# Optimization experiments

Measured on AMD Instinct MI355X. Metric: run time of the kernel, lower is better.

## Reference

```python
import jax
import jax.numpy as jnp
from jax import lax

D_MODEL = 1024
BATCH = 16
SEQ = 256
DEPTH = 2
DEC_BATCH = 8
DEC_SEQ = 1024
PAST_LEN = 256

GRID_W = 64
NORM_EPS = 1e-6
D_FF = 4 * D_MODEL
N_EVEN = (DEPTH + 1) // 2
N_ODD = DEPTH // 2

HEAD_DIM = 64
A_HEADS = 8
A_KV_HEADS = 2
A_WIDTH = A_HEADS * HEAD_DIM
A_KV_WIDTH = A_KV_HEADS * HEAD_DIM
Q_BLOCK = 128
ROPE_THETA = 10000.0
ATTN_SCALE = HEAD_DIM ** -0.5

B_HEADS = 8
B_DK = 64
B_DV = 64
B_FDIM = B_HEADS * B_DK
B_VDIM = B_HEADS * B_DV
B_CHUNK = 64

AB_SIZES = (A_WIDTH, A_KV_WIDTH, A_KV_WIDTH, B_FDIM, B_FDIM, B_FDIM, B_VDIM, B_VDIM)
AB_IN = A_WIDTH + 2 * A_KV_WIDTH + 3 * B_FDIM + 2 * B_VDIM
AB_OUT = A_WIDTH + B_VDIM

C_N = 64
C_HEADS = D_MODEL // C_N
DECAY_LORA = 64
AAA_LORA = 64
GATE_LORA = 128
LN_X_EPS = 64e-5


def rms_norm(x, w):
    xf = x.astype(jnp.float32)
    y = xf * lax.rsqrt(jnp.mean(xf * xf, axis=-1, keepdims=True) + NORM_EPS)
    return (y * w.astype(jnp.float32)).astype(x.dtype)


def adaln_vectors(cvec, w, b):
    m = jax.nn.silu(cvec) @ w + b
    return jnp.split(m[:, None, :], 6, axis=-1)


def modulate(h, shift, scale):
    return h * (1 + scale) + shift


def axial_rope_tables(n_tok):
    rows = n_tok // GRID_W
    row = jnp.repeat(jnp.arange(rows), GRID_W).astype(jnp.float32)
    col = jnp.tile(jnp.arange(GRID_W), rows).astype(jnp.float32)
    ax = HEAD_DIM // 2
    inv = ROPE_THETA ** (-jnp.arange(0, ax, 2, dtype=jnp.float32) / ax)
    ang = jnp.concatenate([row[:, None] * inv, col[:, None] * inv], axis=-1)
    return jnp.cos(ang), jnp.sin(ang)


def apply_rope(x, cos, sin):
    xf = x.astype(jnp.float32).reshape(x.shape[:-1] + (HEAD_DIM // 2, 2))
    x0, x1 = xf[..., 0], xf[..., 1]
    c = cos[None, :, None, :]
    s = sin[None, :, None, :]
    out = jnp.stack([x0 * c - x1 * s, x0 * s + x1 * c], axis=-1).reshape(x.shape)
    return out.astype(x.dtype)


def block_attention(q, k, v):
    bsz, n_q, n_h, hd = q.shape
    n_kv = k.shape[2]
    grp = n_h // n_kv
    n_blk = n_q // Q_BLOCK
    qb = jnp.moveaxis(q.reshape(bsz, n_blk, Q_BLOCK, n_kv, grp, hd), 1, 0)

    def one_block(q_blk):
        s = jnp.einsum('bqkgd,btkd->bkgqt', q_blk, k, preferred_element_type=jnp.float32) * ATTN_SCALE
        p = jax.nn.softmax(s, axis=-1).astype(v.dtype)
        return jnp.einsum('bkgqt,btkd->bqkgd', p, v)

    out = lax.map(one_block, qb)
    return jnp.moveaxis(out, 0, 1).reshape(bsz, n_q, n_h * hd)


def gla_chunkwise(q, log_f, k, v, s0):
    bsz, n_tok, n_h, dk = q.shape
    dv = v.shape[-1]
    n_c = n_tok // B_CHUNK
    q, log_f, k = (t.reshape(bsz, n_c, B_CHUNK, n_h, dk) for t in (q, log_f, k))
    v = v.reshape(bsz, n_c, B_CHUNK, n_h, dv)
    b = jnp.cumsum(log_f, axis=2)
    b_end = b[:, :, -1]
    q_dec = q * jnp.exp(b)
    k_inv = k * jnp.exp(-b)
    mask = jnp.tril(jnp.ones((B_CHUNK, B_CHUNK), dtype=bool))
    att = jnp.where(mask, jnp.einsum('bnchk,bnshk->bnhcs', q_dec, k_inv), 0.0)
    o_intra = jnp.einsum('bnhcs,bnshv->bnchv', att, v)
    k_end = k * jnp.exp(b_end[:, :, None] - b)
    ds = jnp.einsum('bnchk,bnchv->bnhkv', k_end, v)
    decay = jnp.exp(b_end)

    def step(s, inp):
        dec, d = inp
        return dec[..., None] * s + d, s

    s_final, s_start = lax.scan(step, s0.astype(jnp.float32), (jnp.moveaxis(decay, 1, 0), jnp.moveaxis(ds, 1, 0)))
    s_start = jnp.moveaxis(s_start, 0, 1)
    o_inter = jnp.einsum('bnchk,bnhkv->bnchv', q_dec, s_start)
    return (o_intra + o_inter).reshape(bsz, n_tok, n_h, dv), s_final


def even_mixer(h, w_in, w_out, q_norm, k_norm, lb, g_norm, ctx):
    bsz, n_tok, _ = h.shape
    offs = []
    acc = 0
    for size in AB_SIZES[:-1]:
        acc += size
        offs.append(acc)
    qa, ka, va, qb, fa, fb, vb, gb = jnp.split(h @ w_in, offs, axis=-1)
    qa = rms_norm(qa.reshape(bsz, n_tok, A_HEADS, HEAD_DIM), q_norm)
    ka = rms_norm(ka.reshape(bsz, n_tok, A_KV_HEADS, HEAD_DIM), k_norm)
    va = va.reshape(bsz, n_tok, A_KV_HEADS, HEAD_DIM)
    if ctx is None:
        keys, vals = ka, va
        s0_f = jnp.zeros((bsz, B_HEADS, B_DK, B_DV), jnp.float32)
        s0_b = s0_f
    else:
        ctx_k, ctx_v, s0_f, s0_b = ctx
        cos, sin = axial_rope_tables(n_tok)
        qa = apply_rope(qa, cos, sin)
        keys = jnp.concatenate([apply_rope(ka, cos, sin), ctx_k.astype(ka.dtype)], axis=1)
        vals = jnp.concatenate([va, ctx_v.astype(va.dtype)], axis=1)
    oa = block_attention(qa, keys, vals)
    lb = lb.reshape(B_HEADS, B_DK)

    def heads_b(t, d):
        return t.astype(jnp.float32).reshape(bsz, n_tok, B_HEADS, d)

    q = jax.nn.silu(heads_b(qb, B_DK))
    v = heads_b(vb, B_DV)
    f_f = lb + (1 - lb) * jax.nn.sigmoid(heads_b(fa, B_DK))
    f_b = lb + (1 - lb) * jax.nn.sigmoid(heads_b(fb, B_DK))
    o_f, s_f = gla_chunkwise(q, jnp.log(f_f), 1 - f_f, v, s0_f)
    o_b, s_b = gla_chunkwise(q[:, ::-1], jnp.log(f_b)[:, ::-1], (1 - f_b)[:, ::-1], v[:, ::-1], s0_b)
    o = rms_norm(o_f + o_b[:, ::-1], g_norm) * jax.nn.silu(heads_b(gb, B_DV))
    ob = o.reshape(bsz, n_tok, B_VDIM).astype(h.dtype)
    y = jnp.concatenate([oa, ob], axis=-1) @ w_out
    return y, (ka, va, s_f, s_b)


def token_shift(x):
    half = x.shape[-1] // 2
    xp = jnp.pad(x, ((0, 0), (1, 1), (0, 0)))
    shifted = jnp.concatenate([xp[:, :-2, :half], xp[:, 2:, half:]], axis=-1)
    return shifted - x


def rwkv7_scan(r, w, k, v, kk, a, s0):
    def step(s, inp):
        r_t, w_t, k_t, v_t, kk_t, a_t = inp
        sa = jnp.einsum('bhvk,bhk->bhv', s, -kk_t)
        s = s * w_t[:, :, None, :] + sa[..., None] * (kk_t * a_t)[:, :, None, :] + v_t[..., None] * k_t[:, :, None, :]
        return s, jnp.einsum('bhvk,bhk->bhv', s, r_t)

    xs = tuple(jnp.moveaxis(t, 1, 0) for t in (r, w, k, v, kk, a))
    s_fin, ys = lax.scan(step, s0.astype(jnp.float32), xs)
    return jnp.moveaxis(ys, 0, 1), s_fin


def odd_mixer(h, mix, wr, wk, wv, wo, w0, w1, w2, a0, a1, a2, g1, g2, k_k, k_a, r_k, ln_w, ln_b, ctx):
    bsz, n_tok, _ = h.shape

    def heads(t):
        return t.astype(jnp.float32).reshape(bsz, n_tok, C_HEADS, C_N)

    xx = token_shift(h)
    xr, xw, xk, xv, xa, xg = [h + xx * mix[i] for i in range(6)]
    r = heads(xr @ wr)
    k = heads(xk @ wk)
    v = heads(xv @ wv)
    g = jax.nn.sigmoid(xg @ g1) @ g2
    kk = k * k_k.astype(jnp.float32).reshape(C_HEADS, C_N)
    kk = kk * lax.rsqrt(jnp.maximum(jnp.sum(kk * kk, axis=-1, keepdims=True), 1e-24))
    k_a_h = k_a.astype(jnp.float32).reshape(C_HEADS, C_N)
    r_k_f = r_k.astype(jnp.float32)
    if ctx is None:
        s0_f = jnp.zeros((bsz, C_HEADS, C_N, C_N), jnp.float32)
        s0_b = s0_f
    else:
        s0_f, s0_b = ctx

    def direction(d, s0):
        w_log = -jax.nn.softplus(-(w0[d] + jnp.tanh(xw @ w1[d]) @ w2[d]).astype(jnp.float32)) - 0.5
        decay = heads(jnp.exp(-jnp.exp(w_log)))
        a = heads(jax.nn.sigmoid((a0[d] + (xa @ a1[d]) @ a2[d]).astype(jnp.float32)))
        kd = k * (1 + (a - 1) * k_a_h)
        seq = (r, decay, kd, v, kk, a)
        if d == 1:
            seq = tuple(t[:, ::-1] for t in seq)
        y, s_fin = rwkv7_scan(*seq, s0)
        if d == 1:
            y = y[:, ::-1]
        bonus = jnp.sum(r * kd * r_k_f, axis=-1, keepdims=True) * v
        return y, bonus, s_fin

    y_f, bonus_f, s_f = direction(0, s0_f)
    y_b, bonus_b, s_b = direction(1, s0_b)
    y = y_f + y_b
    mu = jnp.mean(y, axis=-1, keepdims=True)
    var = jnp.mean(jnp.square(y - mu), axis=-1, keepdims=True)
    yn = ((y - mu) * lax.rsqrt(var + LN_X_EPS)).reshape(bsz, n_tok, D_MODEL) * ln_w + ln_b
    out = (yn + (bonus_f + bonus_b).reshape(bsz, n_tok, D_MODEL)) * g
    return out.astype(h.dtype) @ wo, (s_f, s_b)


def sq_relu_mlp(h, w1, w2):
    return jnp.square(jax.nn.relu(h @ w1)) @ w2


def run_trunk(x, cvec, W, lb_all, cache):
    attn_k, attn_v, hg_f, hg_b, rw_f, rw_b = [], [], [], [], [], []
    for l in range(DEPTH):
        j = l // 2
        sh1, sc1, gt1, sh2, sc2, gt2 = adaln_vectors(cvec, W['ada_w'][l], W['ada_b'][l])
        h = modulate(rms_norm(x, W['norm1_w'][l]), sh1, sc1)
        if l % 2 == 0:
            ctx = None if cache is None else (cache['attn_k'][:, j], cache['attn_v'][:, j], cache['hgrn_fwd'][:, j], cache['hgrn_bwd'][:, j])
            y, (k_c, v_c, s_f, s_b) = even_mixer(h, W['ab_w_in'][j], W['ab_w_out'][j], W['attn_q_norm'][j], W['attn_k_norm'][j], lb_all[j], W['hgrn_g_norm'][j], ctx)
            attn_k.append(k_c)
            attn_v.append(v_c)
            hg_f.append(s_f)
            hg_b.append(s_b)
# ... rest of the reference not shown
```

## Files before the change

kernel.hip:

```cpp
#include <hip/hip_runtime.h>
#include <hip/hip_cooperative_groups.h>
#include <stdint.h>
#include <string.h>
#include <stdio.h>
namespace cg = cooperative_groups;

typedef unsigned short bf16_t;
typedef short bf16x8 __attribute__((ext_vector_type(8)));
typedef float f32x4 __attribute__((ext_vector_type(4)));
typedef float f32x16 __attribute__((ext_vector_type(16)));
typedef float f32x2 __attribute__((ext_vector_type(2)));

#define NT 256
#define NTOK 12288
#define NP 4096
#define NPHASES 18
#ifndef ONLY_PHASE
#define ONLY_PHASE -1
#endif

struct TJob { const float* src; bf16_t* dst; int K, N, tile0, pad; };

struct Params {
  const float *x_prompt, *x_sample, *cache_k, *cache_v, *hg_f0, *hg_b0, *rw_f0, *rw_b0, *c, *c_ctx;
  const float *ada_w, *ada_b, *norm1_w, *norm2_w, *q_norm, *k_norm, *hgrn_lb, *g_norm;
  const float *mix, *w0, *a0, *k_k, *k_a, *r_k, *ln_w, *ln_b;
  float *X, *out_k, *out_v, *out_hf, *out_hb, *out_rf, *out_rb;
  bf16_t *w_in_t, *w_out_t, *wr_t, *wk_t, *wv_t, *wo_t, *w1cat_t, *a1cat_t, *g1_t, *w2_t, *a2_t, *g2_t, *mlp1_t, *mlp2_t;
  float* MOD;
  bf16_t* H;
  bf16_t *Qbuf, *Kp, *Ks, *Vtp, *Vts, *HG, *AO, *U;
  float *OF, *OB;
  bf16_t *R, *Kx, *Vx, *LW, *LA, *LG, *E0, *E1, *A0, *A1, *ZO;
  float* BS;
  unsigned* bar;
  TJob jobs[20];
  int njobs, ntiles;
};

typedef float f32x2c __attribute__((ext_vector_type(2)));
typedef __bf16 bf16v2 __attribute__((ext_vector_type(2)));
__device__ __forceinline__ unsigned pk_bf16(float lo, float hi) { f32x2c v = {lo, hi}; bf16v2 b = __builtin_convertvector(v, bf16v2); return __builtin_bit_cast(unsigned, b); }
__device__ __forceinline__ bf16_t f2bf(float v) { return (bf16_t)(pk_bf16(v, 0.f) & 0xffffu); }
__device__ __forceinline__ float bf2f(bf16_t v) { return __uint_as_float(((unsigned)v) << 16); }
__device__ __forceinline__ float bflo(unsigned u) { return __uint_as_float(u << 16); }
__device__ __forceinline__ float bfhi(unsigned u) { return __uint_as_float(u & 0xffff0000u); }
__device__ __forceinline__ float sigmoidf_(float x) { return __builtin_amdgcn_rcpf(1.f + __expf(-x)); }
__device__ __forceinline__ float siluf_(float x) { return x * __builtin_amdgcn_rcpf(1.f + __expf(-x)); }
__device__ __forceinline__ float wave_sum(float v) {
#pragma unroll
  for (int o = 32; o >= 1; o >>= 1) v += __shfl_xor(v, o);
  return v;
}
__device__ __forceinline__ float quad_sum(float v) {
  v += __int_as_float(__builtin_amdgcn_update_dpp(0, __float_as_int(v), 0xB1, 0xF, 0xF, true));
  v += __int_as_float(__builtin_amdgcn_update_dpp(0, __float_as_int(v), 0x4E, 0xF, 0xF, true));
  return v;
}
__device__ __forceinline__ float oct_sum(float v) {
  v += __int_as_float(__builtin_amdgcn_update_dpp(0, __float_as_int(v), 0xB1, 0xF, 0xF, true));
  v += __int_as_float(__builtin_amdgcn_update_dpp(0, __float_as_int(v), 0x4E, 0xF, 0xF, true));
  v += __int_as_float(__builtin_amdgcn_update_dpp(0, __float_as_int(v), 0x141, 0xF, 0xF, true));
  return v;
}
__device__ __forceinline__ float hex_sum(float v) {
  v = oct_sum(v);
  v += __int_as_float(__builtin_amdgcn_update_dpp(0, __float_as_int(v), 0x140, 0xF, 0xF, true));
  return v;
}
__device__ __forceinline__ int mod_index(int row) { return row < NP ? 0 : 1 + ((row - NP) >> 10); }

__device__ __forceinline__ void ada_item(const Params& p, int it, char* smem) {
  const int tid = threadIdx.x;
  float* sil = (float*)smem;
  for (int i = tid; i < 9 * 1024; i += NT) {
    int n = i >> 10, k = i & 1023;
    float cv = n == 0 ? p.c_ctx[k] : p.c[(n - 1) * 1024 + k];
    sil[i] = siluf_(cv);
  }
  __syncthreads();
  const int gcol = it * 64, l = gcol / 6144, j = gcol % 6144;
  const int c4 = tid & 15, ks = tid >> 4;
  const float* wp = p.ada_w + (size_t)l * 1024 * 6144 + (size_t)(ks * 64) * 6144 + j + c4 * 4;
  float acc[9][4];
#pragma unroll
  for (int n = 0; n < 9; ++n) { acc[n][0] = 0.f; acc[n][1] = 0.f; acc[n][2] = 0.f; acc[n][3] = 0.f; }
#pragma unroll 4
  for (int k = 0; k < 64; ++k) {
    const float4 w = *(const float4*)(wp + (size_t)k * 6144);
#pragma unroll
    for (int n = 0; n < 9; ++n) {
      const float s = sil[n * 1024 + ks * 64 + k];
      acc[n][0] += s * w.x; acc[n][1] += s * w.y; acc[n][2] += s * w.z; acc[n][3] += s * w.w;
    }
  }
  __syncthreads();
  float* red = (float*)smem;
#pragma unroll
  for (int n = 0; n < 9; ++n)
#pragma unroll
    for (int q = 0; q < 4; ++q) red[(ks * 9 + n) * 64 + c4 * 4 + q] = acc[n][q];
  __syncthreads();
  for (int o = tid; o < 576; o += NT) {
    const int n = o >> 6, cc = o & 63;
    float s = 0.f;
#pragma unroll
    for (int k2 = 0; k2 < 16; ++k2) s += red[(k2 * 9 + n) * 64 + cc];
    s += p.ada_b[l * 6144 + j + cc];
    p.MOD[(size_t)(l * 9 + n) * 6144 + j + cc] = s;
  }
}

__device__ __forceinline__ void transpose_item(const Params& p, int tix, char* smem) {
  const int tid = threadIdx.x;
  int j = 0;
  while (j + 1 < p.njobs && tix >= p.jobs[j + 1].tile0) ++j;
  const float* src = p.jobs[j].src; bf16_t* dst = p.jobs[j].dst;
  const int K = p.jobs[j].K, N = p.jobs[j].N, lt = tix - p.jobs[j].tile0;
  const int ntn = N >> 6, tk = lt / ntn, tn = lt % ntn;
  float* tile = (float*)smem;
#pragma unroll
  for (int i = 0; i < 4; ++i) {
    const int r = (tid >> 4) + 16 * i, c4 = tid & 15;
    const float4 v = *(const float4*)(src + (size_t)(tk * 64 + r) * N + tn * 64 + c4 * 4);
    float* t = tile + r * 65 + c4 * 4;
    t[0] = v.x; t[1] = v.y; t[2] = v.z; t[3] = v.w;
  }
  __syncthreads();
  const int n = tid >> 2, kc = (tid & 3) * 16;
  unsigned w[8];
#pragma unroll
  for (int i = 0; i < 8; ++i) w[i] = pk_bf16(tile[(kc + 2 * i) * 65 + n], tile[(kc + 2 * i + 1) * 65 + n]);
  uint4* d = (uint4*)(dst + (size_t)(tn * 64 + n) * K + tk * 64 + kc);
  d[0] = make_uint4(w[0], w[1], w[2], w[3]);
  d[1] = make_uint4(w[4], w[5], w[6], w[7]);
}

__device__ __forceinline__ void cache_item(const Params& p, int ci) {
  const int tid = threadIdx.x;
  const int base = (ci & 31) * 8192;
  for (int e = tid; e < 8192; e += NT) {
    const int idx = base + e;
    const int d = idx & 63, kvh = (idx >> 6) & 1, pp = (idx >> 7) & 255, b = idx >> 15;
    if (ci < 32) p.Ks[((size_t)(b * 2 + kvh) * 1280 + 1024 + pp) * 64 + d] = f2bf(p.cache_k[idx]);
    else p.Vts[((size_t)(b * 2 + kvh) * 64 + d) * 1280 + 1024 + pp] = f2bf(p.cache_v[idx]);
  }
}

__device__ __forceinline__ void phase0(const Params& p, char* smem) {
  const int n_ada = 192, n_tr = p.ntiles, n_cc = 64;
  const int total = n_ada + n_tr + n_cc;
  for (int it = blockIdx.x; it < total; it += gridDim.x) {
    if (it < n_ada) ada_item(p, it, smem);
    else if (it < n_ada + n_tr) transpose_item(p, it - n_ada, smem);
    else cache_item(p, it - n_ada - n_tr);
    __syncthreads();
  }
}

__device__ __forceinline__ void prenorm_phase(const Params& p, int layer, int which, bool from_input) {
  const int wave = threadIdx.x >> 6, lane = threadIdx.x & 63;
  const float* nw = (which ? p.norm2_w : p.norm1_w) + layer * 1024;
  for (int row = blockIdx.x * 4 + wave; row < NTOK; row += gridDim.x * 4) {
    const float* xr = from_input ? (row < NP ? p.x_prompt + (size_t)row * 1024 : p.x_sample + (size_t)(row - NP) * 1024)
                                 : p.X + (size_t)row * 1024;
    float4 v[4]; float ss = 0.f;
#pragma unroll
    for (int i = 0; i < 4; ++i) { v[i] = *(const float4*)(xr + i * 256 + lane * 4); ss += v[i].x * v[i].x + v[i].y * v[i].y + v[i].z * v[i].z + v[i].w * v[i].w; }
    ss = wave_sum(ss);
    const float rstd = rsqrtf(ss * (1.f / 1024.f) + 1e-6f);
    const float* md = p.MOD + (size_t)(layer * 9 + mod_index(row)) * 6144;
    const float* sh = md + (which ? 3 : 0) * 1024; const float* sc = md + (which ? 4 : 1) * 1024;
#pragma unroll
    for (int i = 0; i < 4; ++i) {
      const int c = i * 256 + lane * 4;
      const float4 w4 = *(const float4*)(nw + c), s4 = *(const float4*)(sh + c), c4 = *(const float4*)(sc + c);
      const float h0 = v[i].x * rstd * w4.x * (1.f + c4.x) + s4.x, h1 = v[i].y * rstd * w4.y * (1.f + c4.y) + s4.y;
      const float h2 = v[i].z * rstd * w4.z * (1.f + c4.z) + s4.z, h3 = v[i].w * rstd * w4.w * (1.f + c4.w) + s4.w;
      *(uint2*)(p.H + (size_t)row * 1024 + c) = make_uint2(pk_bf16(h0, h1), pk_bf16(h2, h3));
    }
  }
}

struct ALoadPlain {
  const bf16_t* A; int lda;
  __device__ __forceinline__ uint4 operator()(int row, int k) const { return *(const uint4*)(A + (size_t)row * lda + k); }
};
struct ALoadShift {
  const bf16_t* H; const float* mix;
  __device__ __forceinline__ uint4 operator()(int row, int k) const {
    const uint4 h = *(const uint4*)(H + (size_t)row * 1024 + k);
    int tl, T;
    if (row < NP) { tl = row & 255; T = 256; } else { tl = (row - NP) & 1023; T = 1024; }
    uint4 s = make_uint4(0, 0, 0, 0);
    if (k < 512) { if (tl > 0) s = *(const uint4*)(H + (size_t)(row - 1) * 1024 + k); }
    else { if (tl < T - 1) s = *(const uint4*)(H + (size_t)(row + 1) * 1024 + k); }
    const float4 m0 = *(const float4*)(mix + k), m1 = *(const float4*)(mix + k + 4);
    uint4 o;
    { float a = bflo(h.x), b = bfhi(h.x); o.x = pk_bf16(a + (bflo(s.x) - a) * m0.x, b + (bfhi(s.x) - b) * m0.y); }
    { float a = bflo(h.y), b = bfhi(h.y); o.y = pk_bf16(a + (bflo(s.y) - a) * m0.z, b + (bfhi(s.y) - b) * m0.w); }
    { float a = bflo(h.z), b = bfhi(h.z); o.z = pk_bf16(a + (bflo(s.z) - a) * m1.x, b + (bfhi(s.z) - b) * m1.y); }
    { float a = bflo(h.w), b = bfhi(h.w); o.w = pk_bf16(a + (bflo(s.w) - a) * m1.z, b + (bfhi(s.w) - b) * m1.w); }
    return o;
  }
};

template <class AL, class EP>
__device__ __forceinline__ void gemm_tile(const AL& al, const bf16_t* __restrict__ Bt, int K, int tm, int tn, const EP& ep, char* smem) {
  const int tid = threadIdx.x, lane = tid & 63, wid = tid >> 6, wm = wid >> 1, wn = wid & 1;
  const int fr = lane & 15, fq = lane >> 4;
  char* sA = smem; char* sB = smem + 32768;
  f32x4 acc[4][4];
#pragma unroll
  for (int a = 0; a < 4; ++a)
#pragma unroll
    for (int b = 0; b < 4; ++b) acc[a][b] = (f32x4){0.f, 0.f, 0.f, 0.f};
  uint4 pa[4], pb[4];
  const int nk = K >> 6;
  const int cr0 = tid >> 3, cc = tid & 7;
  const int soff = cr0 * 128 + ((cc ^ ((cr0 >> 1) & 7)) << 4);
  const bf16_t* bp = Bt + (size_t)(tn * 128 + cr0) * K + cc * 8;
#define GLOAD(kt) do { _Pragma("unroll") for (int i = 0; i < 4; ++i) { pa[i] = al(tm * 128 + cr0 + 32 * i, (kt) * 64 + cc * 8); pb[i] = *(const uint4*)(bp + (size_t)(32 * i) * K + (kt) * 64); } } while (0)
#define SSTORE(buf) do { _Pragma("unroll") for (int i = 0; i < 4; ++i) { *(uint4*)(sA + (buf) * 16384 + soff + i * 4096) = pa[i]; *(uint4*)(sB + (buf) * 16384 + soff + i * 4096) = pb[i]; } } while (0)
  GLOAD(0); SSTORE(0); __syncthreads();
  for (int kt = 0; kt < nk; ++kt) {
    const int buf = kt & 1;
    if (kt + 1 < nk) GLOAD(kt + 1);
#pragma unroll
    for (int kk = 0; kk < 2; ++kk) {
      bf16x8 af[4], bfr[4];
#pragma unroll
      for (int mi = 0; mi < 4; ++mi) { const int r = wm * 64 + mi * 16 + fr, c = kk * 4 + fq; af[mi] = *(const bf16x8*)(sA + buf * 16384 + r * 128 + ((c ^ ((r >> 1) & 7)) << 4)); }
#pragma unroll
      for (int ni = 0; ni < 4; ++ni) { const int r = wn * 64 + ni * 16 + fr, c = kk * 4 + fq; bfr[ni] = *(const bf16x8*)(sB + buf * 16384 + r * 128 + ((c ^ ((r >> 1) & 7)) << 4)); }
#pragma unroll
      for (int mi = 0; mi < 4; ++mi)
#pragma unroll
        for (int ni = 0; ni < 4; ++ni) acc[mi][ni] = __builtin_amdgcn_mfma_f32_16x16x32_bf16(bfr[ni], af[mi], acc[mi][ni], 0, 0, 0);
    }
    if (kt + 1 < nk) SSTORE(buf ^ 1);
    __syncthreads();
  }
#undef GLOAD
#undef SSTORE
  ep(acc, tm * 128 + wm * 64, tn * 128 + wn * 64, lane);
}

#define LAS3 __attribute__((address_space(3)))
template <int OFF>
__device__ __forceinline__ bf16x8 lds_rd128(unsigned addr) { bf16x8 v; asm volatile("ds_read_b128 %0, %1 offset:%2" : "=v"(v) : "v"(addr), "n"(OFF) : "memory"); return v; }
template <class EP>
__device__ __forceinline__ void gemm_tile_glds(const bf16_t* __restrict__ A, int lda, const bf16_t* __restrict__ Bt, int K, int tm, int tn, const EP& ep, char* smem) {
  const int tid = threadIdx.x, lane = tid & 63, wid = __builtin_amdgcn_readfirstlane(tid >> 6), wm = wid >> 1, wn = wid & 1;
  const int fr = lane & 15, fq = lane >> 4;
  f32x4 acc[4][4];
#pragma unroll
  for (int a = 0; a < 4; ++a)
#pragma unroll
    for (int b = 0; b < 4; ++b) acc[a][b] = (f32x4){0.f, 0.f, 0.f, 0.f};
  const int nk = K >> 6;
  const int lr = lane >> 3, c0 = (lane & 7) ^ (lr >> 1);
  const bf16_t* pa = A + (size_t)(tm * 128 + wid * 32 + lr) * lda;
// ... 75 lines not shown
          for (int ni = 0; ni < 4; ++ni) *(f32x4*)(p.out_k + (size_t)row * 128 + kvh * 64 + ni * 16 + fq * 4) = (f32x4){y[ni][0], y[ni][1], y[ni][2], y[ni][3]};
        }
        if (sample) {
          const int tl = (row - NP) & 1023;
          const float rp = (float)(tl >> 6), cp = (float)(tl & 63);
#pragma unroll
          for (int ni = 0; ni < 4; ++ni)
#pragma unroll
            for (int jp = 0; jp < 2; ++jp) {
              const int i = (ni * 16 + fq * 4 + jp * 2) >> 1;
              const float pos = i < 16 ? rp : cp;
              const float inv = exp2f(-(float)(i & 15) * 0.83048202372184058696f);
              const float ang = pos * inv;
              const float s = __sinf(ang), c = __cosf(ang);
              const float x0 = y[ni][2 * jp], x1 = y[ni][2 * jp + 1];
              y[ni][2 * jp] = x0 * c - x1 * s; y[ni][2 * jp + 1] = x0 * s + x1 * c;
            }
        }
        if (isq) {
          const float qs = 0.125f * 1.44269504088896f;
#pragma unroll
          for (int ni = 0; ni < 4; ++ni)
            *(uint2*)(p.Qbuf + (size_t)row * 512 + col0 + ni * 16 + fq * 4) = make_uint2(pk_bf16(y[ni][0] * qs, y[ni][1] * qs), pk_bf16(y[ni][2] * qs, y[ni][3] * qs));
        } else {
          const int kvh = (col0 - 512) >> 6;
          bf16_t* kd;
          if (!sample) kd = p.Kp + ((size_t)((row >> 8) * 2 + kvh) * 256 + (row & 255)) * 64;
          else kd = p.Ks + ((size_t)(((row - NP) >> 10) * 2 + kvh) * 1280 + ((row - NP) & 1023)) * 64;
#pragma unroll
          for (int ni = 0; ni < 4; ++ni)
            *(uint2*)(kd + ni * 16 + fq * 4) = make_uint2(pk_bf16(y[ni][0], y[ni][1]), pk_bf16(y[ni][2], y[ni][3]));
        }
      }
    } else if (col0 < 768) {
      const int kvh = (col0 - 640) >> 6;
#pragma unroll
      for (int mi = 0; mi < 4; ++mi) {
        const int row = row0 + mi * 16 + fr;
#pragma unroll
        for (int ni = 0; ni < 4; ++ni) {
          const int d0 = ni * 16 + fq * 4;
          if (!sample) {
            *(f32x4*)(p.out_v + (size_t)row * 128 + kvh * 64 + d0) = acc[mi][ni];
            bf16_t* vd = p.Vtp + ((size_t)((row >> 8) * 2 + kvh) * 64 + d0) * 256 + (row & 255);
#pragma unroll
            for (int j = 0; j < 4; ++j) vd[j * 256] = f2bf(acc[mi][ni][j]);
          } else {
            bf16_t* vd = p.Vts + ((size_t)(((row - NP) >> 10) * 2 + kvh) * 64 + d0) * 1280 + ((row - NP) & 1023);
#pragma unroll
            for (int j = 0; j < 4; ++j) vd[j * 1280] = f2bf(acc[mi][ni][j]);
          }
        }
      }
    } else {
      const int c0 = col0 - 768, seg = c0 >> 9;
      float oml[4][4];
      if (seg == 1 || seg == 2) {
#pragma unroll
        for (int ni = 0; ni < 4; ++ni)
#pragma unroll
          for (int j = 0; j < 4; ++j) { const int c = (c0 & 511) + ni * 16 + fq * 4 + j; oml[ni][j] = __builtin_amdgcn_rcpf(1.f + __expf(p.hgrn_lb[c] - p.hgrn_lb[512 + c])); }
      }
#pragma unroll
      for (int mi = 0; mi < 4; ++mi) {
        const int row = row0 + mi * 16 + fr;
#pragma unroll
        for (int ni = 0; ni < 4; ++ni) {
          float o[4];
#pragma unroll
          for (int j = 0; j < 4; ++j) {
            const float v = acc[mi][ni][j];
            if (seg == 0 || seg == 4) o[j] = siluf_(v);
            else if (seg == 3) o[j] = v;
            else o[j] = oml[ni][j] * sigmoidf_(-v);
          }
          *(uint2*)(p.HG + (size_t)row * 2560 + c0 + ni * 16 + fq * 4) = make_uint2(pk_bf16(o[0], o[1]), pk_bf16(o[2], o[3]));
        }
      }
    }
  }
};

struct EpiResid {
  const Params* pp; int layer, gidx; bool from_input; bool dry = false;
  __device__ __forceinline__ void operator()(f32x4 (&acc)[4][4], int row0, int col0, int lane) const {
    const Params& p = *pp;
    if (dry && p.njobs >= 0) return;
    const int fr = lane & 15, fq = lane >> 4;
    const float* gt = p.MOD + (size_t)(layer * 9 + mod_index(row0)) * 6144 + gidx * 1024;
#pragma unroll
    for (int mi = 0; mi < 4; ++mi) {
      const int row = row0 + mi * 16 + fr;
      const float* base = from_input ? (row < NP ? p.x_prompt + (size_t)row * 1024 : p.x_sample + (size_t)(row - NP) * 1024) : p.X + (size_t)row * 1024;
#pragma unroll
      for (int ni = 0; ni < 4; ++ni) {
        const int col = col0 + ni * 16 + fq * 4;
        const f32x4 b = *(const f32x4*)(base + col), g = *(const f32x4*)(gt + col);
        *(f32x4*)(p.X + (size_t)row * 1024 + col) = b + g * acc[mi][ni];
      }
    }
  }
};

template <int ACT>
struct EpiAct {
  bf16_t* O; int ldo; const float* bias;
  __device__ __forceinline__ void operator()(f32x4 (&acc)[4][4], int row0, int col0, int lane) const {
    const int fr = lane & 15, fq = lane >> 4;
#pragma unroll
    for (int ni = 0; ni < 4; ++ni) {
      const int col = col0 + ni * 16 + fq * 4;
      f32x4 bv = (f32x4){0.f, 0.f, 0.f, 0.f};
      if (ACT >= 4) bv = *(const f32x4*)(bias + col);
#pragma unroll
      for (int mi = 0; mi < 4; ++mi) {
        const int row = row0 + mi * 16 + fr;
        float o[4];
#pragma unroll
        for (int j = 0; j < 4; ++j) {
          const float v = acc[mi][ni][j] + bv[j];
          if (ACT == 0) o[j] = v;
          else if (ACT == 1) { const float r = fmaxf(v, 0.f); o[j] = r * r; }
          else if (ACT == 2) o[j] = 1.f - 2.f * __builtin_amdgcn_rcpf(1.f + __expf(2.f * v));
          else if (ACT == 3 || ACT == 5) o[j] = sigmoidf_(v);
          else o[j] = 0.60653065971263342f * sigmoidf_(v);
        }
        *(uint2*)(O + (size_t)row * ldo + col) = make_uint2(pk_bf16(o[0], o[1]), pk_bf16(o[2], o[3]));
      }
    }
  }
};

struct EpiRwkvOut {
  const Params* pp;
  __device__ __forceinline__ void operator()(f32x4 (&acc)[4][4], int row0, int col0, int lane) const {
    const Params& p = *pp;
    const int fr = lane & 15, fq = lane >> 4, h = col0 >> 6;
#pragma unroll
    for (int mi = 0; mi < 4; ++mi) {
      const int row = row0 + mi * 16 + fr;
      float y[4][4]; float s = 0.f;
#pragma unroll
      for (int ni = 0; ni < 4; ++ni) {
        const size_t idx = (size_t)row * 1024 + col0 + ni * 16 + fq * 4;
        const uint2 a = *(const uint2*)(p.E0 + idx), b = *(const uint2*)(p.E1 + idx);
        y[ni][0] = bflo(a.x) + bflo(b.x); y[ni][1] = bfhi(a.x) + bfhi(b.x); y[ni][2] = bflo(a.y) + bflo(b.y); y[ni][3] = bfhi(a.y) + bfhi(b.y);
        s += (y[ni][0] + y[ni][1]) + (y[ni][2] + y[ni][3]);
      }
      s += __shfl_xor(s, 16); s += __shfl_xor(s, 32);
      const float mu = s * (1.f / 64.f);
      float q = 0.f;
#pragma unroll
      for (int ni = 0; ni < 4; ++ni)
#pragma unroll
        for (int j = 0; j < 4; ++j) { const float d = y[ni][j] - mu; q += d * d; }
      q += __shfl_xor(q, 16); q += __shfl_xor(q, 32);
      const float rs = rsqrtf(q * (1.f / 64.f) + 64e-5f);
      const float bs = p.BS[(size_t)row * 16 + h] + p.BS[(size_t)NTOK * 16 + (size_t)row * 16 + h];
#pragma unroll
      for (int ni = 0; ni < 4; ++ni) {
        const int col = col0 + ni * 16 + fq * 4;
        const size_t idx = (size_t)row * 1024 + col;
        const uint2 vv = *(const uint2*)(p.Vx + idx);
        const f32x4 lw = *(const f32x4*)(p.ln_w + col), lb = *(const f32x4*)(p.ln_b + col);
        const float v0 = bflo(vv.x), v1 = bfhi(vv.x), v2 = bflo(vv.y), v3 = bfhi(vv.y);
        const float o0 = ((y[ni][0] - mu) * rs * lw[0] + lb[0] + bs * v0) * acc[mi][ni][0];
        const float o1 = ((y[ni][1] - mu) * rs * lw[1] + lb[1] + bs * v1) * acc[mi][ni][1];
        const float o2 = ((y[ni][2] - mu) * rs * lw[2] + lb[2] + bs * v2) * acc[mi][ni][2];
        const float o3 = ((y[ni][3] - mu) * rs * lw[3] + lb[3] + bs * v3) * acc[mi][ni][3];
        *(uint2*)(p.ZO + idx) = make_uint2(pk_bf16(o0, o1), pk_bf16(o2, o3));
      }
    }
  }
};

template <class EP>
__device__ __forceinline__ void gemm_phase(const ALoadPlain& al, const bf16_t* Bt, int K, int ntn, const EP& ep, char* smem) {
  const int nunits = (NTOK / 128) * ntn;
  for (int u = blockIdx.x; u < nunits; u += gridDim.x) gemm_tile_glds(al.A, al.lda, Bt, K, u / ntn, u % ntn, ep, smem);
}

// ... 351 lines not shown
    else if (s < 16) { EpiAct<0> ep{p.Kx, 1024, nullptr}; gemm_tile_glds(p.E1, 1024, p.wk_t, 1024, tm, s - 8, ep, smem); }
    else if (s < 24) { EpiAct<0> ep{p.Vx, 1024, nullptr}; gemm_tile_glds(p.A1, 1024, p.wv_t, 1024, tm, s - 16, ep, smem); }
    else if (s == 24) { ALoadShift al{p.H, p.mix + 1 * 1024}; EpiAct<2> ep{p.LW, 128, nullptr}; gemm_tile(al, p.w1cat_t, 1024, tm, 0, ep, smem); }
    else if (s == 25) { ALoadShift al{p.H, p.mix + 4 * 1024}; EpiAct<0> ep{p.LA, 128, nullptr}; gemm_tile(al, p.a1cat_t, 1024, tm, 0, ep, smem); }
    else { ALoadShift al{p.H, p.mix + 5 * 1024}; EpiAct<3> ep{p.LG, 128, nullptr}; gemm_tile(al, p.g1_t, 1024, tm, 0, ep, smem); }
  }
}
__device__ __forceinline__ void rwkv_lora2_phase(const Params& p, char* smem) {
  const int nunits = 96 * 32;
  for (int u = blockIdx.x; u < nunits; u += gridDim.x) {
    const int tm = u >> 5, s = u & 31, which = s >> 3, tn = s & 7;
    const int d = which & 1;
    if (which < 2) { ALoadPlain al{p.LW + d * 64, 128}; EpiAct<4> ep{d ? p.E1 : p.E0, 1024, p.w0 + d * 1024}; gemm_tile_glds(al.A, al.lda, p.w2_t + (size_t)d * 65536, 64, tm, tn, ep, smem); }
    else { ALoadPlain al{p.LA + d * 64, 128}; EpiAct<5> ep{d ? p.A1 : p.A0, 1024, p.a0 + d * 1024}; gemm_tile_glds(al.A, al.lda, p.a2_t + (size_t)d * 65536, 64, tm, tn, ep, smem); }
  }
}


#define XB_TMO      128
#define XB_XCNT(j)  (256  + 64 * (j))
#define XB_XSUB(j)  (1280 + 64 * (j))
#define XB_XGEN(j)  (2304 + 64 * (j))
#define XB_TOP      3328
#define XB_TOPGEN   3392
#define XCD_BAR_WORDS 3456
#define XB_SPIN_CAP (1u << 22)
#define LAS __attribute__((address_space(3)))
__device__ __forceinline__ unsigned xb_ld(unsigned* p)              { return __hip_atomic_load(p, __ATOMIC_RELAXED, __HIP_MEMORY_SCOPE_AGENT); }
__device__ __forceinline__ unsigned xb_add(unsigned* p, unsigned v) { return __hip_atomic_fetch_add(p, v, __ATOMIC_RELAXED, __HIP_MEMORY_SCOPE_AGENT); }
__device__ __forceinline__ unsigned xb_xcc_id() { return (unsigned)__builtin_amdgcn_s_getreg((3 << 11) | 20) & 0xFu; }
#define XB_SPIN(cond, bar) do { unsigned _sp = 0; while (cond) { __builtin_amdgcn_s_sleep(1); \
    if ((++_sp & 255u) == 0u) { if (xb_ld(&(bar)[XB_TMO])) break; if (_sp > XB_SPIN_CAP) { atomicAdd(&(bar)[XB_TMO], 1u); break; } } } } while (0)
struct XcdBarrier { unsigned* bar; unsigned x; volatile LAS unsigned* st; };
__device__ __forceinline__ XcdBarrier xcd_barrier_post(unsigned* bar, volatile LAS unsigned* st) {
    XcdBarrier b; b.bar = bar; b.x = xb_xcc_id(); b.st = st;
    if (threadIdx.x == 0) (void)xb_add(&bar[XB_XCNT(b.x)], 1u);
    return b;
}
__device__ __forceinline__ void xcd_barrier_complete(unsigned* bar, unsigned x, unsigned& nloc, unsigned& nx) {
    const unsigned G = gridDim.x * gridDim.y * gridDim.z;
    unsigned sum, cnt, mine, sp = 0u;
    for (;;) {
        sum = 0u; cnt = 0u; mine = 0u;
#pragma unroll
        for (unsigned j = 0; j < 16; ++j) { const unsigned c = xb_ld(&bar[XB_XCNT(j)]); sum += c; cnt += (c > 0u) ? 1u : 0u; mine = (j == x) ? c : mine; }
        if (sum == G) break;
        __builtin_amdgcn_s_sleep(1);
        if ((++sp & 255u) == 0u) { if (xb_ld(&bar[XB_TMO])) break; if (sp > XB_SPIN_CAP) { atomicAdd(&bar[XB_TMO], 1u); break; } }
    }
    nloc = mine > 0u ? mine : 1u; nx = cnt > 0u ? cnt : 1u;
}
__device__ __forceinline__ void xcd_barrier(const XcdBarrier& b) {
    asm volatile("s_waitcnt vmcnt(0)" ::: "memory");
    __syncthreads();
    if (threadIdx.x == 0) {
        unsigned* bar = b.bar;
        __builtin_amdgcn_s_waitcnt(0);
        unsigned nloc = b.st[0], nx = b.st[1];
        if (nloc == 0u) { xcd_barrier_complete(bar, b.x, nloc, nx); b.st[0] = nloc; b.st[1] = nx; }
        const unsigned old = xb_add(&bar[XB_XSUB(b.x)], 1u);
        const unsigned gen = old / nloc;
        if (old + 1u == (gen + 1u) * nloc) {
            __builtin_amdgcn_fence(__ATOMIC_RELEASE, "agent");
            asm volatile("s_waitcnt vmcnt(0)" ::: "memory");
            const unsigned og = xb_add(&bar[XB_TOP], 1u);
            const unsigned tg = og / nx;
            if (og + 1u == (tg + 1u) * nx) xb_add(&bar[XB_TOPGEN], 1u);
            else XB_SPIN(xb_ld(&bar[XB_TOPGEN]) == tg, bar);
            __builtin_amdgcn_fence(__ATOMIC_ACQUIRE, "agent");
            xb_add(&bar[XB_XGEN(b.x)], 1u);
            asm volatile("s_waitcnt vmcnt(0)" ::: "memory");
        } else {
            XB_SPIN(xb_ld(&bar[XB_XGEN(b.x)]) == gen, bar);
            __builtin_amdgcn_fence(__ATOMIC_ACQUIRE, "agent");
            asm volatile("s_waitcnt vmcnt(0)" ::: "memory");
        }
    }
    __syncthreads();
}

__device__ __forceinline__ void run_phase(const Params& p, int ph, char* smem, bool dry = false) {
  switch (ph) {
    case 0: if (ONLY_PHASE < 0 || ONLY_PHASE == 0) phase0(p, smem); break;
    case 1: if (ONLY_PHASE < 0 || ONLY_PHASE == 1) prenorm_phase(p, 0, 0, true); break;
    case 2: if (ONLY_PHASE < 0 || ONLY_PHASE == 2) { ALoadPlain al{p.H, 1024}; EpiWin ep{&p}; gemm_phase(al, p.w_in_t, 1024, 26, ep, smem); } break;
    case 3: if (ONLY_PHASE < 0 || ONLY_PHASE == 3) mix0_phase(p, smem); break;
    case 4: if (ONLY_PHASE < 0 || ONLY_PHASE == 4) hgrn_combine_phase(p); break;
    case 5: if (ONLY_PHASE < 0 || ONLY_PHASE == 5) { ALoadPlain al{p.AO, 1024}; EpiResid ep{&p, 0, 2, true}; gemm_phase(al, p.w_out_t, 1024, 8, ep, smem); } break;
    case 6: if (ONLY_PHASE < 0 || ONLY_PHASE == 6) prenorm_phase(p, 0, 1, false); break;
    case 7: if (ONLY_PHASE < 0 || ONLY_PHASE == 7) { ALoadPlain al{p.H, 1024}; EpiAct<1> ep{p.U, 4096, nullptr}; gemm_phase(al, p.mlp1_t, 1024, 32, ep, smem); } break;
    case 8: if (ONLY_PHASE < 0 || ONLY_PHASE == 8) { ALoadPlain al{p.U, 4096}; EpiResid ep{&p, 0, 5, false, dry}; gemm_phase(al, p.mlp2_t, 4096, 8, ep, smem); } break;
    case 9: if (ONLY_PHASE < 0 || ONLY_PHASE == 9) prenorm_phase(p, 1, 0, false); break;
    case 10: if (ONLY_PHASE < 0 || ONLY_PHASE == 10) rwkv_proj_phase(p, smem); break;
    case 11: if (ONLY_PHASE < 0 || ONLY_PHASE == 11) rwkv_lora2_phase(p, smem); break;
    case 12: if (ONLY_PHASE < 0 || ONLY_PHASE == 12) rwkv_scan_phase(p, smem, dry); break;
    case 13: if (ONLY_PHASE < 0 || ONLY_PHASE == 13) { ALoadPlain al{p.LG, 128}; EpiRwkvOut ep{&p}; gemm_phase(al, p.g2_t, 128, 8, ep, smem); } break;
    case 14: if (ONLY_PHASE < 0 || ONLY_PHASE == 14) { ALoadPlain al{p.ZO, 1024}; EpiResid ep{&p, 1, 2, false, dry}; gemm_phase(al, p.wo_t, 1024, 8, ep, smem); } break;
    case 15: if (ONLY_PHASE < 0 || ONLY_PHASE == 15) prenorm_phase(p, 1, 1, false); break;
    case 16: if (ONLY_PHASE < 0 || ONLY_PHASE == 16) { ALoadPlain al{p.H, 1024}; EpiAct<1> ep{p.U, 4096, nullptr}; gemm_phase(al, p.mlp1_t + (size_t)4096 * 1024, 1024, 32, ep, smem); } break;
    case 17: if (ONLY_PHASE < 0 || ONLY_PHASE == 17) { ALoadPlain al{p.U, 4096}; EpiResid ep{&p, 1, 5, false, dry}; gemm_phase(al, p.mlp2_t + (size_t)4096 * 1024, 4096, 8, ep, smem); } break;
    case 18: blend_phase(p); break;
    default: break;
  }
}

__global__ void __launch_bounds__(NT, 2) fwd_kernel(const Params p_unused, int ph_lo, int ph_hi) {
  const Params& p = *(const Params*)__builtin_amdgcn_kernarg_segment_ptr();
  __shared__ __attribute__((aligned(16))) char smem[65536];
  __shared__ uint4 xb_words;
  if (threadIdx.x == 0) xb_words = make_uint4(0u, 0u, 0u, 0u);
  __syncthreads();
  XcdBarrier xb = xcd_barrier_post(p.bar, (volatile LAS unsigned*)&xb_words);
  if (ph_hi < 0) cg::this_grid().sync();
#ifndef PROBE_MASK
#define PROBE_MASK 0
#endif
#ifndef PROBE_DRY
#define PROBE_DRY 0
#endif
#define PHASE(n, sync_) { if ((PROBE_MASK >> n) & 1) { run_phase(p, n, smem); xcd_barrier(xb); } if ((PROBE_DRY >> n) & 1) { run_phase(p, n, smem, true); xcd_barrier(xb); } run_phase(p, n, smem); if (sync_) xcd_barrier(xb); }
  PHASE(0, 1) PHASE(1, 1) PHASE(2, 1) PHASE(3, 1) PHASE(4, 1) PHASE(5, 1) PHASE(6, 1) PHASE(7, 1) PHASE(8, 1) PHASE(9, 1) PHASE(18, 1)
  PHASE(10, 1) PHASE(11, 1) PHASE(12, 1) PHASE(13, 1) PHASE(14, 1) PHASE(15, 1) PHASE(16, 1) PHASE(17, 0)
#undef PHASE
}

extern "C" void kernel_launch(void* const* d_in, const int* in_sizes, int n_in, void* d_out, int out_size, void* d_ws, size_t ws_size, hipStream_t stream) {
  Params p; memset(&p, 0, sizeof(p));
  auto F = [&](int i) { return (const float*)d_in[i]; };
  p.x_prompt = F(0); p.x_sample = F(1); p.cache_k = F(2); p.cache_v = F(3); p.hg_f0 = F(4); p.hg_b0 = F(5); p.rw_f0 = F(6); p.rw_b0 = F(7);
  p.c = F(8); p.c_ctx = F(9); p.ada_w = F(10); p.ada_b = F(11); p.norm1_w = F(12); p.norm2_w = F(13);
  p.q_norm = F(16); p.k_norm = F(17); p.hgrn_lb = F(18); p.g_norm = F(19); p.mix = F(20);
  p.w0 = F(25); p.a0 = F(28); p.k_k = F(33); p.k_a = F(34); p.r_k = F(35); p.ln_w = F(36); p.ln_b = F(37);
  float* out = (float*)d_out;
  p.X = out; p.out_k = out + 12582912; p.out_v = out + 13107200; p.out_hf = out + 13631488; p.out_hb = out + 14155776;
  p.out_rf = out + 14680064; p.out_rb = out + 15728640;
  char* ws = (char*)d_ws; size_t off = 16384;
  p.bar = (unsigned*)ws;
  auto alloc = [&](size_t bytes) { char* r = ws + off; off += (bytes + 255) & ~(size_t)255; return r; };
  const size_t M1 = (size_t)1024 * 1024;
  p.w_in_t = (bf16_t*)alloc((size_t)3328 * 1024 * 2); p.w_out_t = (bf16_t*)alloc(M1 * 2);
  p.wr_t = (bf16_t*)alloc(M1 * 2); p.wk_t = (bf16_t*)alloc(M1 * 2); p.wv_t = (bf16_t*)alloc(M1 * 2); p.wo_t = (bf16_t*)alloc(M1 * 2);
  p.w1cat_t = (bf16_t*)alloc(128 * 1024 * 2); p.a1cat_t = (bf16_t*)alloc(128 * 1024 * 2); p.g1_t = (bf16_t*)alloc(128 * 1024 * 2);
  p.w2_t = (bf16_t*)alloc(2 * 1024 * 64 * 2); p.a2_t = (bf16_t*)alloc(2 * 1024 * 64 * 2); p.g2_t = (bf16_t*)alloc(1024 * 128 * 2);
  p.mlp1_t = (bf16_t*)alloc(2 * 4 * M1 * 2); p.mlp2_t = (bf16_t*)alloc(2 * 4 * M1 * 2);
  p.MOD = (float*)alloc((size_t)2 * 9 * 6144 * 4);
  const size_t TOKD = (size_t)NTOK * 1024;
  p.H = (bf16_t*)alloc(TOKD * 2);
  const size_t regL = off;
  p.Qbuf = (bf16_t*)alloc((size_t)NTOK * 512 * 2);
  p.Kp = (bf16_t*)alloc((size_t)32 * 256 * 64 * 2); p.Ks = (bf16_t*)alloc((size_t)16 * 1280 * 64 * 2);
  p.Vtp = (bf16_t*)alloc((size_t)32 * 64 * 256 * 2); p.Vts = (bf16_t*)alloc((size_t)16 * 64 * 1280 * 2);
  p.HG = (bf16_t*)alloc((size_t)NTOK * 2560 * 2);
  p.OF = (float*)alloc((size_t)NTOK * 512 * 4); p.OB = (float*)alloc((size_t)NTOK * 512 * 4);
  p.AO = (bf16_t*)alloc(TOKD * 2);
  size_t end0 = off;
  off = regL; p.U = (bf16_t*)alloc((size_t)NTOK * 4096 * 2);
  size_t endU = off;
  off = regL;
  p.R = (bf16_t*)alloc(TOKD * 2); p.Kx = (bf16_t*)alloc(TOKD * 2); p.Vx = (bf16_t*)alloc(TOKD * 2);
  p.LW = (bf16_t*)alloc((size_t)NTOK * 128 * 2); p.LA = (bf16_t*)alloc((size_t)NTOK * 128 * 2); p.LG = (bf16_t*)alloc((size_t)NTOK * 128 * 2);
  p.E0 = (bf16_t*)alloc(TOKD * 2); p.E1 = (bf16_t*)alloc(TOKD * 2); p.A1 = (bf16_t*)alloc(TOKD * 2);
  p.BS = (float*)alloc((size_t)2 * NTOK * 16 * 4);
  p.A0 = p.H; p.ZO = p.R;
  size_t end1 = off;
  size_t need = end0 > end1 ? end0 : end1; if (endU > need) need = endU;
  if (need > ws_size) fprintf(stderr, "workspace too small: need %zu have %zu\n", need, ws_size);
  int nj = 0, tiles = 0;
  auto job = [&](const float* src, bf16_t* dst, int K, int N) { p.jobs[nj].src = src; p.jobs[nj].dst = dst; p.jobs[nj].K = K; p.jobs[nj].N = N; p.jobs[nj].tile0 = tiles; p.jobs[nj].pad = 0; tiles += (K / 64) * (N / 64); ++nj; };
  job(F(38), p.mlp1_t, 1024, 4096); job(F(38) + 4 * M1, p.mlp1_t + 4 * M1, 1024, 4096);
  job(F(39), p.mlp2_t, 4096, 1024); job(F(39) + 4 * M1, p.mlp2_t + 4 * M1, 4096, 1024);
  job(F(14), p.w_in_t, 1024, 3328); job(F(15), p.w_out_t, 1024, 1024);
  job(F(21), p.wr_t, 1024, 1024); job(F(22), p.wk_t, 1024, 1024); job(F(23), p.wv_t, 1024, 1024); job(F(24), p.wo_t, 1024, 1024);
  job(F(26), p.w1cat_t, 1024, 64); job(F(26) + 65536, p.w1cat_t + 65536, 1024, 64);
  job(F(29), p.a1cat_t, 1024, 64); job(F(29) + 65536, p.a1cat_t + 65536, 1024, 64);
  job(F(31), p.g1_t, 1024, 128);
  job(F(27), p.w2_t, 64, 1024); job(F(27) + 65536, p.w2_t + 65536, 64, 1024);
  job(F(30), p.a2_t, 64, 1024); job(F(30) + 65536, p.a2_t + 65536, 64, 1024);
  job(F(32), p.g2_t, 128, 1024);
  p.njobs = nj; p.ntiles = tiles;

  static int grid_blocks = 0;
  if (!grid_blocks) {
    int dev = 0, cus = 0, per_cu = 0;
    hipGetDevice(&dev);
    hipDeviceGetAttribute(&cus, hipDeviceAttributeMultiprocessorCount, dev);
    hipOccupancyMaxActiveBlocksPerMultiprocessor(&per_cu, fwd_kernel, NT, 0);
    if (per_cu > 2) per_cu = 2;
    if (per_cu < 1) per_cu = 1;
    grid_blocks = cus * per_cu;
  }
  hipMemsetAsync(d_ws, 0, 16384, stream);
  int lo = 0, hi = NPHASES;
  void* args[] = {(void*)&p, (void*)&lo, (void*)&hi};
  hipError_t e = hipLaunchCooperativeKernel((void*)fwd_kernel, dim3(grid_blocks), dim3(NT), args, 0, stream);
  if (e != hipSuccess) fprintf(stderr, "cooperative launch failed: %s (grid %d)\n", hipGetErrorString(e), grid_blocks);
}
```

Before: 1.707 ms.

## Fuse MLP pre-norm into residual epilogue and fold shift into MLP-up bias

Removes the separate norm2 prenorm phases (and their grid barriers) by having the residual GEMM epilogue write the scale-modulated, unnormalized H and accumulate per-row sum of squares with atomics. The MLP-up epilogue then applies rsqrt of that sum and adds a precomputed bias equal to the adaLN shift times W1, computed in a new phase for every layer and modulation group. This trades two full passes over X plus two barriers for atomics, extra epilogue loads, and a change in rounding, since bf16 H is no longer normalized before the GEMM.

```diff
diff --git a/kernel.hip b/kernel.hip
--- a/kernel.hip
+++ b/kernel.hip
@@ -28,6 +28,7 @@
   float *X, *out_k, *out_v, *out_hf, *out_hb, *out_rf, *out_rb;
   bf16_t *w_in_t, *w_out_t, *wr_t, *wk_t, *wv_t, *wo_t, *w1cat_t, *a1cat_t, *g1_t, *w2_t, *a2_t, *g2_t, *mlp1_t, *mlp2_t;
   float* MOD;
+  float *SSQ, *BM;
   bf16_t* H;
   bf16_t *Qbuf, *Kp, *Ks, *Vtp, *Vts, *HG, *AO, *U;
   float *OF, *OB;
@@ -178,6 +179,28 @@
       const float h0 = v[i].x * rstd * w4.x * (1.f + c4.x) + s4.x, h1 = v[i].y * rstd * w4.y * (1.f + c4.y) + s4.y;
       const float h2 = v[i].z * rstd * w4.z * (1.f + c4.z) + s4.z, h3 = v[i].w * rstd * w4.w * (1.f + c4.w) + s4.w;
       *(uint2*)(p.H + (size_t)row * 1024 + c) = make_uint2(pk_bf16(h0, h1), pk_bf16(h2, h3));
+    }
+  }
+}
+
+__device__ __forceinline__ void mlp_bias_phase(const Params& p) {
+  const int gid = blockIdx.x * NT + threadIdx.x, nth = gridDim.x * NT;
+  for (int i = gid; i < 2 * NTOK; i += nth) p.SSQ[i] = 0.f;
+  const int wave = threadIdx.x >> 6, lane = threadIdx.x & 63;
+  for (int o = blockIdx.x * 4 + wave; o < 2 * 4096; o += gridDim.x * 4) {
+    const int l = o >> 12, n = o & 4095;
+    const bf16_t* wrow = p.mlp1_t + (size_t)l * 4096 * 1024 + (size_t)n * 1024 + lane * 16;
+    const uint4 w0 = *(const uint4*)(wrow), w1 = *(const uint4*)(wrow + 8);
+    const float wv[16] = {bflo(w0.x), bfhi(w0.x), bflo(w0.y), bfhi(w0.y), bflo(w0.z), bfhi(w0.z), bflo(w0.w), bfhi(w0.w),
+                          bflo(w1.x), bfhi(w1.x), bflo(w1.y), bfhi(w1.y), bflo(w1.z), bfhi(w1.z), bflo(w1.w), bfhi(w1.w)};
+#pragma unroll 1
+    for (int m = 0; m < 9; ++m) {
+      const float* sh = p.MOD + (size_t)(l * 9 + m) * 6144 + 3 * 1024 + lane * 16;
+      float acc = 0.f;
+#pragma unroll
+      for (int q = 0; q < 4; ++q) { const float4 s4 = *(const float4*)(sh + q * 4); acc += s4.x * wv[q * 4] + s4.y * wv[q * 4 + 1] + s4.z * wv[q * 4 + 2] + s4.w * wv[q * 4 + 3]; }
+      acc = wave_sum(acc);
+      if (lane == 0) p.BM[(size_t)(l * 9 + m) * 4096 + n] = acc;
     }
   }
 }
@@ -419,21 +442,59 @@
 };
 
 struct EpiResid {
-  const Params* pp; int layer, gidx; bool from_input; bool dry = false;
+  const Params* pp; int layer, gidx; bool from_input; bool dry = false; bool fuse_norm2 = false;
   __device__ __forceinline__ void operator()(f32x4 (&acc)[4][4], int row0, int col0, int lane) const {
     const Params& p = *pp;
     if (dry && p.njobs >= 0) return;
     const int fr = lane & 15, fq = lane >> 4;
-    const float* gt = p.MOD + (size_t)(layer * 9 + mod_index(row0)) * 6144 + gidx * 1024;
+    const float* md = p.MOD + (size_t)(layer * 9 + mod_index(row0)) * 6144;
+    const float* gt = md + gidx * 1024;
 #pragma unroll
     for (int mi = 0; mi < 4; ++mi) {
       const int row = row0 + mi * 16 + fr;
       const float* base = from_input ? (row < NP ? p.x_prompt + (size_t)row * 1024 : p.x_sample + (size_t)(row - NP) * 1024) : p.X + (size_t)row * 1024;
+      float ss = 0.f;
 #pragma unroll
       for (int ni = 0; ni < 4; ++ni) {
         const int col = col0 + ni * 16 + fq * 4;
         const f32x4 b = *(const f32x4*)(base + col), g = *(const f32x4*)(gt + col);
-        *(f32x4*)(p.X + (size_t)row * 1024 + col) = b + g * acc[mi][ni];
+        const f32x4 xn = b + g * acc[mi][ni];
+        *(f32x4*)(p.X + (size_t)row * 1024 + col) = xn;
+        if (fuse_norm2) {
+          const f32x4 w2 = *(const f32x4*)(p.norm2_w + layer * 1024 + col), sc = *(const f32x4*)(md + 4 * 1024 + col);
+          const f32x4 hv = xn * (w2 * (sc + 1.f));
+          *(uint2*)(p.H + (size_t)row * 1024 + col) = make_uint2(pk_bf16(hv[0], hv[1]), pk_bf16(hv[2], hv[3]));
+          ss += xn[0] * xn[0] + xn[1] * xn[1] + xn[2] * xn[2] + xn[3] * xn[3];
+        }
+      }
+      if (fuse_norm2) {
+        ss += __shfl_xor(ss, 16); ss += __shfl_xor(ss, 32);
+        if (fq == 0) atomicAdd(p.SSQ + layer * NTOK + row, ss);
+      }
+    }
+  }
+};
+
+struct EpiMlpUp {
+  const Params* pp; int layer;
+  __device__ __forceinline__ void operator()(f32x4 (&acc)[4][4], int row0, int col0, int lane) const {
+    const Params& p = *pp;
+    const int fr = lane & 15, fq = lane >> 4;
+    const float* bm = p.BM + (size_t)(layer * 9 + mod_index(row0)) * 4096;
+    float rs[4];
+#pragma unroll
+    for (int mi = 0; mi < 4; ++mi) rs[mi] = rsqrtf(p.SSQ[layer * NTOK + row0 + mi * 16 + fr] * (1.f / 1024.f) + 1e-6f);
+#pragma unroll
+    for (int ni = 0; ni < 4; ++ni) {
+      const int col = col0 + ni * 16 + fq * 4;
+      const f32x4 bv = *(const f32x4*)(bm + col);
+#pragma unroll
+      for (int mi = 0; mi < 4; ++mi) {
+        const int row = row0 + mi * 16 + fr;
+        float o[4];
+#pragma unroll
+        for (int j = 0; j < 4; ++j) { const float r = fmaxf(acc[mi][ni][j] * rs[mi] + bv[j], 0.f); o[j] = r * r; }
+        *(uint2*)(p.U + (size_t)row * 4096 + col) = make_uint2(pk_bf16(o[0], o[1]), pk_bf16(o[2], o[3]));
       }
     }
   }
@@ -951,22 +1012,22 @@
 __device__ __forceinline__ void run_phase(const Params& p, int ph, char* smem, bool dry = false) {
   switch (ph) {
     case 0: if (ONLY_PHASE < 0 || ONLY_PHASE == 0) phase0(p, smem); break;
-    case 1: if (ONLY_PHASE < 0 || ONLY_PHASE == 1) prenorm_phase(p, 0, 0, true); break;
+    case 1: if (ONLY_PHASE < 0 || ONLY_PHASE == 1) { prenorm_phase(p, 0, 0, true); mlp_bias_phase(p); } break;
     case 2: if (ONLY_PHASE < 0 || ONLY_PHASE == 2) { ALoadPlain al{p.H, 1024}; EpiWin ep{&p}; gemm_phase(al, p.w_in_t, 1024, 26, ep, smem); } break;
     case 3: if (ONLY_PHASE < 0 || ONLY_PHASE == 3) mix0_phase(p, smem); break;
     case 4: if (ONLY_PHASE < 0 || ONLY_PHASE == 4) hgrn_combine_phase(p); break;
-    case 5: if (ONLY_PHASE < 0 || ONLY_PHASE == 5) { ALoadPlain al{p.AO, 1024}; EpiResid ep{&p, 0, 2, true}; gemm_phase(al, p.w_out_t, 1024, 8, ep, smem); } break;
+    case 5: if (ONLY_PHASE < 0 || ONLY_PHASE == 5) { ALoadPlain al{p.AO, 1024}; EpiResid ep{&p, 0, 2, true, false, true}; gemm_phase(al, p.w_out_t, 1024, 8, ep, smem); } break;
     case 6: if (ONLY_PHASE < 0 || ONLY_PHASE == 6) prenorm_phase(p, 0, 1, false); break;
-    case 7: if (ONLY_PHASE < 0 || ONLY_PHASE == 7) { ALoadPlain al{p.H, 1024}; EpiAct<1> ep{p.U, 4096, nullptr}; gemm_phase(al, p.mlp1_t, 1024, 32, ep, smem); } break;
+    case 7: if (ONLY_PHASE < 0 || ONLY_PHASE == 7) { ALoadPlain al{p.H, 1024}; EpiMlpUp ep{&p, 0}; gemm_phase(al, p.mlp1_t, 1024, 32, ep, smem); } break;
     case 8: if (ONLY_PHASE < 0 || ONLY_PHASE == 8) { ALoadPlain al{p.U, 4096}; EpiResid ep{&p, 0, 5, false, dry}; gemm_phase(al, p.mlp2_t, 4096, 8, ep, smem); } break;
     case 9: if (ONLY_PHASE < 0 || ONLY_PHASE == 9) prenorm_phase(p, 1, 0, false); break;
     case 10: if (ONLY_PHASE < 0 || ONLY_PHASE == 10) rwkv_proj_phase(p, smem); break;
     case 11: if (ONLY_PHASE < 0 || ONLY_PHASE == 11) rwkv_lora2_phase(p, smem); break;
     case 12: if (ONLY_PHASE < 0 || ONLY_PHASE == 12) rwkv_scan_phase(p, smem, dry); break;
     case 13: if (ONLY_PHASE < 0 || ONLY_PHASE == 13) { ALoadPlain al{p.LG, 128}; EpiRwkvOut ep{&p}; gemm_phase(al, p.g2_t, 128, 8, ep, smem); } break;
-    case 14: if (ONLY_PHASE < 0 || ONLY_PHASE == 14) { ALoadPlain al{p.ZO, 1024}; EpiResid ep{&p, 1, 2, false, dry}; gemm_phase(al, p.wo_t, 1024, 8, ep, smem); } break;
+    case 14: if (ONLY_PHASE < 0 || ONLY_PHASE == 14) { ALoadPlain al{p.ZO, 1024}; EpiResid ep{&p, 1, 2, false, dry, true}; gemm_phase(al, p.wo_t, 1024, 8, ep, smem); } break;
     case 15: if (ONLY_PHASE < 0 || ONLY_PHASE == 15) prenorm_phase(p, 1, 1, false); break;
-    case 16: if (ONLY_PHASE < 0 || ONLY_PHASE == 16) { ALoadPlain al{p.H, 1024}; EpiAct<1> ep{p.U, 4096, nullptr}; gemm_phase(al, p.mlp1_t + (size_t)4096 * 1024, 1024, 32, ep, smem); } break;
+    case 16: if (ONLY_PHASE < 0 || ONLY_PHASE == 16) { ALoadPlain al{p.H, 1024}; EpiMlpUp ep{&p, 1}; gemm_phase(al, p.mlp1_t + (size_t)4096 * 1024, 1024, 32, ep, smem); } break;
     case 17: if (ONLY_PHASE < 0 || ONLY_PHASE == 17) { ALoadPlain al{p.U, 4096}; EpiResid ep{&p, 1, 5, false, dry}; gemm_phase(al, p.mlp2_t + (size_t)4096 * 1024, 4096, 8, ep, smem); } break;
     case 18: blend_phase(p); break;
     default: break;
@@ -988,8 +1049,8 @@
 #define PROBE_DRY 0
 #endif
 #define PHASE(n, sync_) { if ((PROBE_MASK >> n) & 1) { run_phase(p, n, smem); xcd_barrier(xb); } if ((PROBE_DRY >> n) & 1) { run_phase(p, n, smem, true); xcd_barrier(xb); } run_phase(p, n, smem); if (sync_) xcd_barrier(xb); }
-  PHASE(0, 1) PHASE(1, 1) PHASE(2, 1) PHASE(3, 1) PHASE(4, 1) PHASE(5, 1) PHASE(6, 1) PHASE(7, 1) PHASE(8, 1) PHASE(9, 1) PHASE(18, 1)
-  PHASE(10, 1) PHASE(11, 1) PHASE(12, 1) PHASE(13, 1) PHASE(14, 1) PHASE(15, 1) PHASE(16, 1) PHASE(17, 0)
+  PHASE(0, 1) PHASE(1, 1) PHASE(2, 1) PHASE(3, 1) PHASE(4, 1) PHASE(5, 1) PHASE(7, 1) PHASE(8, 1) PHASE(9, 1) PHASE(18, 1)
+  PHASE(10, 1) PHASE(11, 1) PHASE(12, 1) PHASE(13, 1) PHASE(14, 1) PHASE(16, 1) PHASE(17, 0)
 #undef PHASE
 }
 
@@ -1013,6 +1074,7 @@
   p.w2_t = (bf16_t*)alloc(2 * 1024 * 64 * 2); p.a2_t = (bf16_t*)alloc(2 * 1024 * 64 * 2); p.g2_t = (bf16_t*)alloc(1024 * 128 * 2);
   p.mlp1_t = (bf16_t*)alloc(2 * 4 * M1 * 2); p.mlp2_t = (bf16_t*)alloc(2 * 4 * M1 * 2);
   p.MOD = (float*)alloc((size_t)2 * 9 * 6144 * 4);
+  p.SSQ = (float*)alloc((size_t)2 * NTOK * 4); p.BM = (float*)alloc((size_t)2 * 9 * 4096 * 4);
   const size_t TOKD = (size_t)NTOK * 1024;
   p.H = (bf16_t*)alloc(TOKD * 2);
   const size_t regL = off;
```

After: 1.694 ms. Within noise of the previous version (-0.7%).
